# Kernel optimization log

Hardware: AMD Instinct MI355X
Metric: run time of the kernel (lower is better)

## Reference

```python
import jax, jax.numpy as jnp
from jax import lax
import numpy as np

D_MODEL = 1024
BATCH = 1
SEQ = 16384
DEPTH = 2
DEC_BATCH = 8
DEC_SEQ = 64
PAST_LEN = 1024

CHUNK = 64
HEAD_DIM = 64
A_Q_HEADS = 8
A_KV_HEADS = 2
A_GROUP = A_Q_HEADS // A_KV_HEADS
A_WINDOW = 128
A_PREV_CHUNKS = A_WINDOW // CHUNK
ROPE_THETA = 500000.0
ROPE_DIM = HEAD_DIM // 4
B_HEADS = 8
B_PREV_CHUNKS = 8
B_REACH = B_PREV_CHUNKS * CHUNK
REL_CLIP = 128
C_HEADS = 4
C_KEY_DIM = 128
C_VAL_DIM = 128
REC_BLOCK = 16
D_FF = 2816
CONV_W = 3
NORM_EPS = 1e-6
NEG_INF = -1e30

A_Q_W = A_Q_HEADS * HEAD_DIM
A_KV_W = A_KV_HEADS * HEAD_DIM
B_W = B_HEADS * HEAD_DIM
C_K_W = C_HEADS * C_KEY_DIM
C_V_W = C_HEADS * C_VAL_DIM
IN_SPLITS = (A_Q_W, A_KV_W, A_KV_W, B_W, B_W, B_W, C_K_W, C_V_W, C_K_W, C_V_W, D_MODEL, D_MODEL, D_MODEL)
IN_W = sum(IN_SPLITS)
IN_OFFSETS = tuple(int(o) for o in np.cumsum(IN_SPLITS)[:-1])


def _rmsnorm(x, g):
    xf = x.astype(jnp.float32)
    y = xf * lax.rsqrt(jnp.mean(xf * xf, axis=-1, keepdims=True) + NORM_EPS)
    return (y * g.astype(jnp.float32)).astype(x.dtype)


def _rope(x, pos):
    half = ROPE_DIM // 2
    inv_freq = ROPE_THETA ** (-jnp.arange(0, ROPE_DIM, 2, dtype=jnp.float32) / ROPE_DIM)
    ang = pos.astype(jnp.float32)[:, None] * inv_freq[None, :]
    cos = jnp.cos(ang)[None, :, None, :]
    sin = jnp.sin(ang)[None, :, None, :]
    xr = x[..., :ROPE_DIM].astype(jnp.float32)
    x1, x2 = xr[..., :half], xr[..., half:]
    rot = jnp.concatenate([x1 * cos - x2 * sin, x2 * cos + x1 * sin], axis=-1)
    return jnp.concatenate([rot.astype(x.dtype), x[..., ROPE_DIM:]], axis=-1)


def _chunk_band(x, prev):
    b, t, h, d = x.shape
    nc = t // CHUNK
    xc = x.reshape(b, nc, CHUNK, h, d)
    xp = jnp.pad(xc, ((0, 0), (prev, 0), (0, 0), (0, 0), (0, 0)))
    band = jnp.stack([xp[:, m:m + nc] for m in range(prev + 1)], axis=2)
    return band.reshape(b, nc, (prev + 1) * CHUNK, h, d)


def _band_valid(nc, prev):
    src = jnp.arange(nc)[:, None] - prev + jnp.arange(prev + 1)[None, :]
    return jnp.repeat(src >= 0, CHUNK, axis=1)


def _softmax_with_sink(s, sink):
    sink_col = jnp.broadcast_to(sink, s.shape[:-1] + (1,))
    p = jax.nn.softmax(jnp.concatenate([s, sink_col], axis=-1), axis=-1)
    return p[..., :-1]


def _rel_bias(table, rel):
    idx = jnp.clip(rel, -REL_CLIP, REL_CLIP) + REL_CLIP
    return table[:, idx].astype(jnp.float32)


def _swa_prompt(q, k, v, sinks):
    b, t = q.shape[:2]
    nc = t // CHUNK
    qc = q.reshape(b, nc, CHUNK, A_KV_HEADS, A_GROUP, HEAD_DIM)
    kb = _chunk_band(k, A_PREV_CHUNKS)
    vb = _chunk_band(v, A_PREV_CHUNKS)
    s = jnp.einsum('bnqhgd,bnkhd->bnhgqk', qc, kb).astype(jnp.float32) * (HEAD_DIM ** -0.5)
    valid = _band_valid(nc, A_PREV_CHUNKS)
    s = jnp.where(valid[None, :, None, None, None, :], s, NEG_INF)
    p = _softmax_with_sink(s, sinks.astype(jnp.float32).reshape(A_KV_HEADS, A_GROUP, 1, 1))
    o = jnp.einsum('bnhgqk,bnkhd->bnqhgd', p.astype(v.dtype), vb)
    return o.reshape(b, t, A_Q_W)


def _swa_step(q, k, v, k_cache, v_cache, sinks):
    b, t = q.shape[:2]
    kk = jnp.concatenate([k_cache.astype(k.dtype), k], axis=1)
    vv = jnp.concatenate([v_cache.astype(v.dtype), v], axis=1)
    qg = q.reshape(b, t, A_KV_HEADS, A_GROUP, HEAD_DIM)
    s = jnp.einsum('bqhgd,bkhd->bhgqk', qg, kk).astype(jnp.float32) * (HEAD_DIM ** -0.5)
    p = _softmax_with_sink(s, sinks.astype(jnp.float32).reshape(A_KV_HEADS, A_GROUP, 1, 1))
    o = jnp.einsum('bhgqk,bkhd->bqhgd', p.astype(v.dtype), vv)
    return o.reshape(b, t, A_Q_W), kk[:, t:], vv[:, t:]


def _band_prompt(q, k, v, rel_table):
    b, t = q.shape[:2]
    nc = t // CHUNK
    width = (B_PREV_CHUNKS + 1) * CHUNK
    qc = q.reshape(b, nc, CHUNK, B_HEADS, HEAD_DIM)
    kb = _chunk_band(k, B_PREV_CHUNKS)
    vb = _chunk_band(v, B_PREV_CHUNKS)
    rel = B_REACH + jnp.arange(CHUNK)[:, None] - jnp.arange(width)[None, :]
    bias = _rel_bias(rel_table, rel)
    s = jnp.einsum('bnqhd,bnkhd->bnhqk', qc, kb).astype(jnp.float32) * (HEAD_DIM ** -0.5) + bias[None, None]
    valid = _band_valid(nc, B_PREV_CHUNKS)
    s = jnp.where(valid[None, :, None, None, :], s, NEG_INF)
    p = jax.nn.softmax(s, axis=-1)
    o = jnp.einsum('bnhqk,bnkhd->bnqhd', p.astype(v.dtype), vb)
    return o.reshape(b, t, B_W)


def _band_step(q, k, v, k_cache, v_cache, rel_table):
    b, t = q.shape[:2]
    r = k_cache.shape[1]
    kk = jnp.concatenate([k_cache.astype(k.dtype), k], axis=1)
    vv = jnp.concatenate([v_cache.astype(v.dtype), v], axis=1)
    rel = (r + jnp.arange(t))[:, None] - jnp.arange(r + t)[None, :]
    bias = _rel_bias(rel_table, rel)
    s = jnp.einsum('bqhd,bkhd->bhqk', q, kk).astype(jnp.float32) * (HEAD_DIM ** -0.5) + bias[None]
    p = jax.nn.softmax(s, axis=-1)
    o = jnp.einsum('bhqk,bkhd->bqhd', p.astype(v.dtype), vv)
    return o.reshape(b, t, B_W), kk[:, t:], vv[:, t:]


def _hgrn2_scan(log_f, k, v, q, s0):
    b, t, h, dk = k.shape
    dv = v.shape[-1]
    pad = (-t) % REC_BLOCK
    n = (t + pad) // REC_BLOCK

    def blocks(a):
        a = jnp.pad(a, ((0, 0), (0, pad), (0, 0), (0, 0)))
        return a.reshape(b, n, REC_BLOCK, h, a.shape[-1]).transpose(1, 0, 3, 2, 4)

    lf, kk, vv, qq = blocks(log_f), blocks(k), blocks(v), blocks(q)
    cum = jnp.cumsum(lf, axis=3)
    last = cum[:, :, :, -1:, :]
    causal = jnp.tril(jnp.ones((REC_BLOCK, REC_BLOCK), dtype=bool))[:, :, None]
    diff = cum[:, :, :, :, None, :] - cum[:, :, :, None, :, :]
    decay = jnp.where(causal, jnp.exp(jnp.where(causal, diff, 0.0)), 0.0)
    scores = jnp.einsum('nbhtk,nbhsk,nbhtsk->nbhts', qq, kk, decay)
    o_intra = jnp.einsum('nbhts,nbhsv->nbhtv', scores, vv)
    q_dec = qq * jnp.exp(cum)
    k_dec = kk * jnp.exp(last - cum)
    blk_decay = jnp.exp(last[:, :, :, 0, :])

    def step(state, xs):
        qd, kd, vb, dec = xs
        o = jnp.einsum('bhtk,bhkv->bhtv', qd, state)
        state = dec[..., None] * state + jnp.einsum('bhtk,bhtv->bhkv', kd, vb)
        return state, o

    s_fin, o_inter = lax.scan(step, s0, (q_dec, k_dec, vv, blk_decay))
    o = (o_intra + o_inter).transpose(1, 0, 3, 2, 4).reshape(b, n * REC_BLOCK, h, dv)
    return o[:, :t], s_fin


def _hgrn2_branch(f_pre, i_in, q_pre, og, lb, c_norm, s0):
    f32 = jnp.float32
    b, t = f_pre.shape[:2]
    shp_k = (b, t, C_HEADS, C_KEY_DIM)
    lbh = lb.astype(f32).reshape(C_HEADS, C_KEY_DIM)
    z = f_pre.astype(f32).reshape(shp_k)
    log_f = jnp.logaddexp(jnp.log(lbh), jnp.log1p(-lbh) + jax.nn.log_sigmoid(z))
    k = -jnp.expm1(log_f)
    q = jax.nn.silu(q_pre.astype(f32)).reshape(shp_k)
    v = i_in.astype(f32).reshape(b, t, C_HEADS, C_VAL_DIM)
    o, s_fin = _hgrn2_scan(log_f, k, v, q, s0.astype(f32))
    o = o * lax.rsqrt(jnp.mean(o * o, axis=-1, keepdims=True) + NORM_EPS)
    o = o * c_norm.astype(f32).reshape(C_HEADS, C_VAL_DIM)
    o = o.reshape(b, t, C_V_W) * jax.nn.silu(og.astype(f32))
    return o.astype(f_pre.dtype), s_fin


def _layer(x, pos, lw, cache):
    (norm1, w_in, sinks, rel_table, lb, c_norm, wa, wb, wc, w_out,
     norm2, w_up, w_conv, b_conv, w_down) = lw
    b, t, _ = x.shape
    h = _rmsnorm(x, norm1)
    aq, ak, av, bq, bk, bv, cf, ci, cq, cog, ga, gb, gc = jnp.split(h @ w_in, IN_OFFSETS, axis=-1)
    aq = _rope(aq.reshape(b, t, A_Q_HEADS, HEAD_DIM), pos)
    ak = _rope(ak.reshape(b, t, A_KV_HEADS, HEAD_DIM), pos)
    av = av.reshape(b, t, A_KV_HEADS, HEAD_DIM)
    bq = bq.reshape(b, t, B_HEADS, HEAD_DIM)
    bk = bk.reshape(b, t, B_HEADS, HEAD_DIM)
    bv = bv.reshape(b, t, B_HEADS, HEAD_DIM)
    if cache is None:
        oa = _swa_prompt(aq, ak, av, sinks)
        ra = min(A_WINDOW, t)
        na_k, na_v = ak[:, t - ra:], av[:, t - ra:]
        ob = _band_prompt(bq, bk, bv, rel_table)
        rb = min(B_REACH, t)
        nb_k, nb_v = bk[:, t - rb:], bv[:, t - rb:]
        s0 = jnp.zeros((b, C_HEADS, C_KEY_DIM, C_VAL_DIM), jnp.float32)
        conv_prev = jnp.zeros((b, CONV_W - 1, 2 * D_FF), x.dtype)
    else:
        ca_k, ca_v, cb_k, cb_v, s0, conv_prev = cache
        oa, na_k, na_v = _swa_step(aq, ak, av, ca_k, ca_v, sinks)
        ob, nb_k, nb_v = _band_step(bq, bk, bv, cb_k, cb_v, rel_table)
    oc, nc_state = _hgrn2_branch(cf, ci, cq, cog, lb, c_norm, s0)
    mix = (jax.nn.sigmoid(ga) * (oa @ wa)
           + jax.nn.sigmoid(gb) * (ob @ wb)
           + jax.nn.sigmoid(gc) * (oc @ wc))
    x = x + mix @ w_out
    h2 = _rmsnorm(x, norm2)
    up = h2 @ w_up
    ext = jnp.concatenate([conv_prev.astype(up.dtype), up], axis=1)
    conv = b_conv
    for j in range(CONV_W):
        conv = conv + ext[:, j:j + t] * w_conv[j]
    u, g = jnp.split(conv, 2, axis=-1)
    x = x + (u * jax.nn.gelu(g)) @ w_down
    new_conv = ext[:, t:]
    return x, (na_k, na_v, nb_k, nb_v, nc_state, new_conv)


def setup_inputs(seed: int = 0) -> dict:
    key = jax.random.key(seed)
    ks = jax.random.split(key, 26)
    f32 = jnp.float32

    def nrm(k, shape, scale):
        return jax.random.normal(k, shape, f32) * scale

    ra = min(A_WINDOW, PAST_LEN)
    rb = min(B_REACH, PAST_LEN)
    return {
        'x_prompt': nrm(ks[0], (BATCH, SEQ, D_MODEL), 1.0),
        'x_sample': nrm(ks[1], (DEC_BATCH, DEC_SEQ, D_MODEL), 1.0),
        'cache_a_k': nrm(ks[2], (DEPTH, DEC_BATCH, ra, A_KV_HEADS, HEAD_DIM), 1.0),
        'cache_a_v': nrm(ks[3], (DEPTH, DEC_BATCH, ra, A_KV_HEADS, HEAD_DIM), 1.0),
        'cache_b_k': nrm(ks[4], (DEPTH, DEC_BATCH, rb, B_HEADS, HEAD_DIM), 1.0),
        'cache_b_v': nrm(ks[5], (DEPTH, DEC_BATCH, rb, B_HEADS, HEAD_DIM), 1.0),
# ... rest of the reference not shown
```

## Files before the change

### kernel.hip

```cpp
#include <hip/hip_runtime.h>
#include <hip/hip_cooperative_groups.h>
#include <cstdio>
namespace cg = cooperative_groups;

typedef unsigned short u16;
using bf16x8 = __attribute__((ext_vector_type(8))) short;
using f32x4 = __attribute__((ext_vector_type(4))) float;
#define DI __device__ __forceinline__
#define MFMA16(a, b, c) __builtin_amdgcn_mfma_f32_16x16x32_bf16((a), (b), (c), 0, 0, 0)

#ifndef PHM
#define PHM 0xFFFF
#endif
#ifndef USE_CG_SYNC
#define USE_CG_SYNC 0
#endif

constexpr int DM = 1024, TP = 16384, TS = 512, T = TP + TS, NBATCH = 8;
constexpr int INW = 7424, NIN1 = 4352;
constexpr int DFF = 2816, DFF2 = 5632;
constexpr int KA_ROWS = TP + NBATCH * 192, KB_ROWS = TP + NBATCH * 576;
constexpr int NT = 256;
constexpr float EPS = 1e-6f;
constexpr int LDS_BYTES = 73728 + 1024;

constexpr size_t OFF_BAR   = 0;
constexpr size_t OFF_ROWSQ1 = 16384;
constexpr size_t OFF_ROWSQ2 = OFF_ROWSQ1 + 67584;
constexpr size_t OFF_DECAY = OFF_ROWSQ2 + 67584;
constexpr size_t OFF_WMIX  = OFF_DECAY + 262144;
constexpr size_t W_IN_B = (size_t)INW * 1024 * 2, W_BR_B = (size_t)1024 * 512 * 2, W_OUT_B = (size_t)1024 * 1024 * 2;
constexpr size_t OFF_WIN = OFF_WMIX, OFF_WA = OFF_WIN + W_IN_B, OFF_WB = OFF_WA + W_BR_B, OFF_WC = OFF_WB + W_BR_B, OFF_WOUT = OFF_WC + W_BR_B;
constexpr size_t OFF_XB    = OFF_WOUT + W_OUT_B;
constexpr size_t OFF_ST    = OFF_XB + (size_t)T * 1024 * 2;
constexpr size_t OFF_WUP = OFF_ST, OFF_WDOWN = OFF_ST + (size_t)DFF2 * 1024 * 2;
constexpr size_t OFF_QA    = OFF_ST + (size_t)128 * 4 * 16384 * 4;
constexpr size_t PLANE = (size_t)T * 512 * 2;
constexpr size_t OFF_QB    = OFF_QA + PLANE;
constexpr size_t OFF_KA    = OFF_QB + PLANE;
constexpr size_t OFF_VTA   = OFF_KA + (size_t)KA_ROWS * 128 * 2;
constexpr size_t OFF_KB    = OFF_VTA + (size_t)KA_ROWS * 128 * 2;
constexpr size_t OFF_VTB   = OFF_KB + (size_t)KB_ROWS * 512 * 2;
constexpr size_t OFF_HF    = OFF_VTB + (size_t)KB_ROWS * 512 * 2;
constexpr size_t OFF_HI = OFF_HF + PLANE, OFF_HQ = OFF_HI + PLANE, OFF_HOG = OFF_HQ + PLANE;
constexpr size_t WS_END = OFF_HOG + PLANE;
constexpr size_t OFF_MIX = OFF_HF;
constexpr size_t OFF_ACT = OFF_QA;
static_assert(OFF_ACT + (size_t)T * DFF * 2 <= WS_END, "act fits");

constexpr size_t O_X = 0;
constexpr size_t O_AKP = (size_t)T * 1024;
constexpr size_t O_AVP = O_AKP + 32768;
constexpr size_t O_BKP = O_AVP + 32768;
constexpr size_t O_BVP = O_BKP + 524288;
constexpr size_t O_CP  = O_BVP + 524288;
constexpr size_t O_CVP = O_CP + 131072;
constexpr size_t O_AKS = O_CVP + 22528;
constexpr size_t O_AVS = O_AKS + 262144;
constexpr size_t O_BKS = O_AVS + 262144;
constexpr size_t O_BVS = O_BKS + 4194304;
constexpr size_t O_CS  = O_BVS + 4194304;
constexpr size_t O_CVS = O_CS + 1048576;
constexpr size_t O_END = O_CVS + 180224;

struct Params { const float* in[24]; float* out; unsigned char* ws; };

DI u16 f2bf(float x) { unsigned u = __float_as_uint(x); u += 0x7fffu + ((u >> 16) & 1u); return (u16)(u >> 16); }
DI float bf2f(u16 v) { return __uint_as_float(((unsigned)v) << 16); }
DI unsigned pack2(float a, float b) { return (unsigned)f2bf(a) | ((unsigned)f2bf(b) << 16); }
DI float lo_f(unsigned u) { return __uint_as_float(u << 16); }
DI float hi_f(unsigned u) { return __uint_as_float(u & 0xffff0000u); }
DI float wave_sum(float v) {
#pragma unroll
  for (int o = 32; o >= 1; o >>= 1) v += __shfl_xor(v, o, 64);
  return v;
}
DI int tidx() { int t = threadIdx.x; asm volatile("" : "+v"(t)); return t; }
DI float sigmoidf_(float x) { return 1.f / (1.f + __expf(-x)); }
DI int krowA(int tok) { if (tok < TP) return tok; int s = tok - TP; return TP + (s >> 6) * 192 + 128 + (s & 63); }
DI int krowB(int tok) { if (tok < TP) return tok; int s = tok - TP; return TP + (s >> 6) * 576 + 512 + (s & 63); }

#define XB_TMO      128
#define XB_XCNT(j)  (256  + 64 * (j))
#define XB_XSUB(j)  (1280 + 64 * (j))
#define XB_XGEN(j)  (2304 + 64 * (j))
#define XB_TOP      3328
#define XB_TOPGEN   3392
#define XCD_BAR_WORDS 3456
#define XB_SPIN_CAP (1u << 24)
#define LAS __attribute__((address_space(3)))
DI unsigned xb_ld(unsigned* p) { return __hip_atomic_load(p, __ATOMIC_RELAXED, __HIP_MEMORY_SCOPE_AGENT); }
DI unsigned xb_add(unsigned* p, unsigned v) { return __hip_atomic_fetch_add(p, v, __ATOMIC_RELAXED, __HIP_MEMORY_SCOPE_AGENT); }
DI unsigned xb_xcc_id() { return (unsigned)__builtin_amdgcn_s_getreg((3 << 11) | 20) & 0xFu; }
#define XB_SPIN(cond, bar) do { unsigned _sp = 0; while (cond) { __builtin_amdgcn_s_sleep(1); \
    if ((++_sp & 255u) == 0u) { if (xb_ld(&(bar)[XB_TMO])) break; if (_sp > XB_SPIN_CAP) { atomicAdd(&(bar)[XB_TMO], 1u); break; } } } } while (0)
// ... 225 lines not shown
  }
}

DI void p1_tile(const Params& p, int l, int rt, int ct, char* smem) {
  const int tid = tidx();
  unsigned char* ws = p.ws;
  float* Ct = (float*)smem; float* rs = (float*)(smem + 73728);
  const float* rowsq1 = (const float*)(ws + OFF_ROWSQ1);
  const int row0 = rt * 128;
  if (tid < 128) rs[tid] = rsqrtf(rowsq1[row0 + tid] * (1.f / 1024.f) + EPS);
  f32x4 acc[4][4];
  gemm_tile<4>(acc, (const u16*)(ws + OFF_XB), 1024, row0, 0, T, (const u16*)(ws + OFF_WIN) + (size_t)ct * 128 * 1024, 1024, 1024, smem);
  acc_to_lds<4>(acc, Ct, rs);
  int kind, cb;
  u16* dst; int dstw;
  bool isB = false; int hplane = 0;
  if (ct < 4)       { kind = 0; cb = ct * 128;        dst = (u16*)(ws + OFF_QA); dstw = 512; }
  else if (ct == 4) { kind = 1; cb = 0;               dst = (u16*)(ws + OFF_KA); dstw = 128; }
  else if (ct == 5) { kind = 2; cb = 0;               dst = (u16*)(ws + OFF_VTA); dstw = 128; }
  else if (ct < 10) { kind = 3; cb = (ct - 6) * 128;  dst = (u16*)(ws + OFF_QB); dstw = 512; isB = true; }
  else if (ct < 14) { kind = 4; cb = (ct - 10) * 128; dst = (u16*)(ws + OFF_KB); dstw = 512; isB = true; }
  else if (ct < 18) { kind = 2; cb = (ct - 14) * 128; dst = (u16*)(ws + OFF_VTB); dstw = 512; isB = true; }
  else { kind = 3; hplane = (ct - 18) >> 2; cb = ((ct - 18) & 3) * 128; dst = (u16*)(ws + OFF_HF + (size_t)hplane * PLANE); dstw = 512; }
  const bool rope = (kind == 0 || kind == 1);
  const bool iskv = (kind == 1 || kind == 2 || kind == 4);
  const int R = isB ? 512 : 128;
  float* cache_p = nullptr; float* cache_s = nullptr;
  if (iskv) {
    const bool isv = (kind == 2);
    cache_p = p.out + (isB ? (isv ? O_BVP : O_BKP) : (isv ? O_AVP : O_AKP)) + (size_t)l * R * dstw;
    cache_s = p.out + (isB ? (isv ? O_BVS : O_BKS) : (isv ? O_AVS : O_AKS)) + (size_t)l * 8 * R * dstw;
  }
#pragma unroll 1
  for (int i = 0; i < 4; ++i) {
    const int item = tid + NT * i; const int r = item >> 3, g = item & 7;
    const int tok = row0 + r;
    float v[16];
#pragma unroll
    for (int q = 0; q < 4; ++q) { const float4 t4 = *(const float4*)(Ct + r * CTS + g * 16 + q * 4); v[q * 4] = t4.x; v[q * 4 + 1] = t4.y; v[q * 4 + 2] = t4.z; v[q * 4 + 3] = t4.w; }
    if (rope && (g & 3) == 0) {
      const float pos = (float)(tok < TP ? tok : 1024 + ((tok - TP) & 63));
#pragma unroll
      for (int d = 0; d < 8; ++d) {
        const float invf = exp2f(-(float)d * (18.931568569324174f / 8.f));
        float sn, cs; sincosf(pos * invf, &sn, &cs);
        const float x1 = v[d], x2 = v[d + 8];
        v[d] = x1 * cs - x2 * sn; v[d + 8] = x2 * cs + x1 * sn;
      }
    }
    const int col = cb + g * 16;
    if (kind != 2) {
      size_t drow;
      if (kind == 1) drow = (size_t)krowA(tok); else if (kind == 4) drow = (size_t)krowB(tok); else drow = (size_t)tok;
      u16* d = dst + drow * dstw + col;
      *(uint4*)d = make_uint4(pack2(v[0], v[1]), pack2(v[2], v[3]), pack2(v[4], v[5]), pack2(v[6], v[7]));
      *(uint4*)(d + 8) = make_uint4(pack2(v[8], v[9]), pack2(v[10], v[11]), pack2(v[12], v[13]), pack2(v[14], v[15]));
    }
    if (iskv) {
      float* cd = nullptr;
      if (tok < TP) { if (tok >= TP - R) cd = cache_p + (size_t)(tok - (TP - R)) * dstw + col; }
      else { const int s = tok - TP; cd = cache_s + ((size_t)(s >> 6) * R + (R - 64) + (s & 63)) * dstw + col; }
      if (cd) {
#pragma unroll
        for (int q = 0; q < 4; ++q) *(float4*)(cd + q * 4) = make_float4(v[q * 4], v[q * 4 + 1], v[q * 4 + 2], v[q * 4 + 3]);
      }
    }
  }
  if (kind == 2) {
    const int ROWS = isB ? KB_ROWS : KA_ROWS;
#pragma unroll 1
    for (int i = 0; i < 8; ++i) {
      const int item = tid + NT * i; const int g8 = item & 15, c = item >> 4;
      float v[8];
#pragma unroll
      for (int q = 0; q < 8; ++q) v[q] = Ct[(g8 * 8 + q) * CTS + c];
      const int tok = row0 + g8 * 8;
      const int kr = isB ? krowB(tok) : krowA(tok);
      *(uint4*)(dst + (size_t)(cb + c) * ROWS + kr) = make_uint4(pack2(v[0], v[1]), pack2(v[2], v[3]), pack2(v[4], v[5]), pack2(v[6], v[7]));
    }
  }
  __syncthreads();
}

template <int NG, bool ISB>
DI void attn_item(const Params& p, int l, int sc, int h, char* smem) {
  const int lane = tidx() & 63, wid = tidx() >> 6, fr = lane & 15, fq = lane >> 4;
  constexpr int KW = ISB ? 512 : 128;
  constexpr int KROWS = ISB ? KB_ROWS : KA_ROWS;
  constexpr int R = ISB ? 512 : 128;
  u16* Q = (u16*)(p.ws + (ISB ? OFF_QB : OFF_QA));
  const u16* Kp = (const u16*)(p.ws + (ISB ? OFF_KB : OFF_KA));
  const u16* Vt = (const u16*)(p.ws + (ISB ? OFF_VTB : OFF_VTA));
  int tokq0, kband0, firstblk;
  if (sc < 256) { tokq0 = sc * 64; kband0 = sc * 64 - R; firstblk = kband0 < 0 ? ((-kband0) >> 4) : 0; }
  else { const int b = sc - 256; tokq0 = TP + b * 64; kband0 = TP + b * (R + 64); firstblk = 0; }
  const int hk = ISB ? h : (h >> 2);
  const int qrow = tokq0 + wid * 16 + fr;
  bf16x8 qf[2];
#pragma unroll
  for (int kk = 0; kk < 2; ++kk) qf[kk] = *(const bf16x8*)(Q + (size_t)qrow * 512 + h * 64 + kk * 32 + fq * 8);
  const float* table = (const float*)smem;
  float tconst = 0.f;
  if (ISB) {
    const float* gt = p.in[11] + (size_t)(l * 8 + h) * 257;
    float* tw = (float*)smem;
    const int t_ = tidx();
    __syncthreads();
    tw[t_] = gt[t_]; if (t_ == 0) tw[256] = gt[256];
    __syncthreads();
    tconst = table[256];
  }
  const int qi = wid * 16 + fr;
  float m_run, l_run;
  if (ISB) { m_run = -1e30f; l_run = 0.f; } else { m_run = p.in[10][l * 8 + h]; l_run = 1.f; }
  f32x4 o[4];
#pragma unroll
  for (int d = 0; d < 4; ++d) o[d] = f32x4{0.f, 0.f, 0.f, 0.f};
#pragma unroll 1
  for (int g = 0; g < NG; ++g) {
    const int fb = firstblk - g * 12;
    if (fb >= 12) continue;
    const int kb0 = kband0 + g * 192;
    f32x4 s[12];
#pragma unroll
    for (int blk = 0; blk < 12; ++blk) {
      f32x4 a = {0.f, 0.f, 0.f, 0.f};
      if (blk == 6) asm volatile("" ::: "memory");
      if (blk >= fb) {
        const u16* kr = Kp + (size_t)(kb0 + blk * 16 + fr) * KW + hk * 64 + fq * 8;
        const bf16x8 k0 = *(const bf16x8*)kr, k1 = *(const bf16x8*)(kr + 32);
        a = MFMA16(k0, qf[0], a); a = MFMA16(k1, qf[1], a);
      }
      s[blk] = a;
    }
    float mx = -1e30f;
#pragma unroll
    for (int blk = 0; blk < 12; ++blk) {
#pragma unroll
      for (int j = 0; j < 4; ++j) {
        float v = s[blk][j] * 0.125f;
        if (ISB) {
          if (g < 2) v += tconst;
          else { int rel = 128 + qi - (blk * 16 + fq * 4 + j); rel = rel < -128 ? -128 : (rel > 128 ? 128 : rel); v += table[rel + 128]; }
        }
        if (blk < fb) v = -1e30f;
        s[blk][j] = v; mx = fmaxf(mx, v);
      }
    }
    mx = fmaxf(mx, __shfl_xor(mx, 16, 64)); mx = fmaxf(mx, __shfl_xor(mx, 32, 64));
    const float m_new = fmaxf(m_run, mx);
    const float scale = __expf(m_run - m_new);
    m_run = m_new;
    float sum = 0.f;
#pragma unroll
    for (int blk = 0; blk < 12; ++blk)
#pragma unroll
      for (int j = 0; j < 4; ++j) { const float e = __expf(s[blk][j] - m_new); s[blk][j] = e; sum += e; }
    sum += __shfl_xor(sum, 16, 64); sum += __shfl_xor(sum, 32, 64);
    l_run = l_run * scale + sum;
#pragma unroll
    for (int d = 0; d < 4; ++d) { o[d][0] *= scale; o[d][1] *= scale; o[d][2] *= scale; o[d][3] *= scale; }
#pragma unroll
    for (int pp = 0; pp < 6; ++pp) {
      if (pp == 2 || pp == 4) asm volatile("" ::: "memory");
      if (2 * pp >= fb) {
        uint4 pk = make_uint4(pack2(s[2 * pp][0], s[2 * pp][1]), pack2(s[2 * pp][2], s[2 * pp][3]),
                              pack2(s[2 * pp + 1][0], s[2 * pp + 1][1]), pack2(s[2 * pp + 1][2], s[2 * pp + 1][3]));
        const bf16x8 pb = __builtin_bit_cast(bf16x8, pk);
#pragma unroll
        for (int d = 0; d < 4; ++d) {
          const u16* vr = Vt + (size_t)(hk * 64 + d * 16 + fr) * KROWS + kb0 + pp * 32 + fq * 4;
          const uint2 lo = *(const uint2*)vr, hi = *(const uint2*)(vr + 16);
          const bf16x8 va = __builtin_bit_cast(bf16x8, make_uint4(lo.x, lo.y, hi.x, hi.y));
          o[d] = MFMA16(va, pb, o[d]);
        }
      }
    }
  }
  const float inv = 1.f / l_run;
#pragma unroll
  for (int d = 0; d < 4; ++d)
    *(uint2*)(Q + (size_t)qrow * 512 + h * 64 + d * 16 + fq * 4) = make_uint2(pack2(o[d][0] * inv, o[d][1] * inv), pack2(o[d][2] * inv, o[d][3] * inv));
}

constexpr int HS = 20;
template <bool OUT>
DI void hgrn_item(const Params& p, int l, int cidx, int h, char* smem) {
  const int tid = tidx(), v = tid & 127, half = tid >> 7;
  unsigned char* ws = p.ws;
  float* qdT = (float*)smem;
  float* kdT = qdT + 128 * HS;
  float* kpT = kdT + 128 * HS;
  float* vS = kpT + 128 * HS;
  float* ob0 = vS + 2048;
  float* AsT = ob0 + 4096;
  float* tot = AsT + 256;
  float* dec = tot + 256;
  const u16* Hf = (const u16*)(ws + OFF_HF); const u16* Hi = (const u16*)(ws + OFF_HI);
  u16* Hq = (u16*)(ws + OFF_HQ); const u16* Hog = (const u16*)(ws + OFF_HOG);
  const bool sample = OUT && cidx >= 128;
  const int tok_base = sample ? TP + (cidx - 128) * 64 : cidx * 128;
  const int nsb = sample ? 4 : 8;
  float lb = 0.f;
  { const int k = tid & 127; if (l == 1) lb = sigmoidf_(p.in[12][512 + h * 128 + k] - p.in[12][h * 128 + k]); }
  float S[64];
  if (OUT) {
    const float* s0 = sample ? p.in[6] + ((size_t)(l * 8 + (cidx - 128)) * 4 + h) * 16384
                             : (const float*)(ws + OFF_ST) + ((size_t)cidx * 4 + h) * 16384;
    const float* ps = s0 + (size_t)(half * 64) * 128 + v;
#pragma unroll
    for (int kk = 0; kk < 64; ++kk) {
      if ((kk & 7) == 0) asm volatile("" : "+v"(ps));
      S[kk] = ps[(kk & 7) * 128];
      if ((kk & 7) == 7) ps += 8 * 128;
    }
  } else {
#pragma unroll
    for (int kk = 0; kk < 64; ++kk) S[kk] = 0.f;
  }
  float lastsum = 0.f;
#pragma unroll 1
  for (int sb = 0; sb < nsb; ++sb) {
    const int tok0 = tok_base + sb * 16;
    __syncthreads();
    float lf[8], kk8[8], q8[8];
    {
      const int k = v;
      float run = 0.f;
#pragma unroll
      for (int i = 0; i < 8; ++i) {
        const size_t off = (size_t)(tok0 + half * 8 + i) * 512 + h * 128 + k;
        const float z = bf2f(Hf[off]);
        const float e = __expf(-fabsf(z));
        const float sp = 1.f / (1.f + e);
        const float sig = z >= 0.f ? sp : e * sp;
        const float nsig = z >= 0.f ? e * sp : sp;
        float lfi;
        if (lb > 0.f) lfi = __logf(lb + (1.f - lb) * sig);
        else lfi = fminf(z, 0.f) - log1pf(e);
        run += lfi; lf[i] = run;
        kk8[i] = (1.f - lb) * nsig;
        if (OUT) { const float qp = bf2f(Hq[off]); q8[i] = qp * sigmoidf_(qp); } else q8[i] = 0.f;
        vS[(half * 8 + i) * 128 + k] = bf2f(Hi[off]);
      }
      tot[half * 128 + k] = run;
    }
    __syncthreads();
    {
      const int k = v;
      const float t0 = tot[k], t1 = tot[128 + k];
      const float last = t0 + t1, base = half ? t0 : 0.f;
      float qd[8], kd[8], kp[8];
#pragma unroll
      for (int i = 0; i < 8; ++i) {
        const float cum = base + lf[i];
        qd[i] = q8[i] * __expf(cum);
        kd[i] = kk8[i] * __expf(last - cum);
        kp[i] = kk8[i] * __expf(fminf(-cum, 80.f));
      }
      float* d0 = kdT + k * HS + half * 8;
      *(float4*)d0 = make_float4(kd[0], kd[1], kd[2], kd[3]); *(float4*)(d0 + 4) = make_float4(kd[4], kd[5], kd[6], kd[7]);
      if (OUT) {
        float* d1 = qdT + k * HS + half * 8; float* d2 = kpT + k * HS + half * 8;
        *(float4*)d1 = make_float4(qd[0], qd[1], qd[2], qd[3]); *(float4*)(d1 + 4) = make_float4(qd[4], qd[5], qd[6], qd[7]);
        *(float4*)d2 = make_float4(kp[0], kp[1], kp[2], kp[3]); *(float4*)(d2 + 4) = make_float4(kp[4], kp[5], kp[6], kp[7]);
// ... 205 lines not shown

DI float gelu_tanh(float g) { const float u = 0.7978845608028654f * (g + 0.044715f * g * g * g); return 0.5f * g * (1.f + tanhf(u)); }
DI void p7_tile(const Params& p, int l, int rt, int ct, char* smem) {
  const int tid = tidx();
  unsigned char* ws = p.ws;
  float* Ct = (float*)smem; float* rs = (float*)(smem + 73728);
  const float* rowsq2 = (const float*)(ws + OFF_ROWSQ2);
  const bool sample = rt >= 131;
  const int base = sample ? TP + (rt - 131) * 128 : rt * 126 - 2;
  const int lo = sample ? TP : 0, hi = sample ? T : TP;
  __syncthreads();
  if (tid < 128) { const int g = base + tid; rs[tid] = (g >= lo && g < hi) ? rsqrtf(rowsq2[g] * (1.f / 1024.f) + EPS) : 0.f; }
  f32x4 acc[4][4];
  gemm_tile<4>(acc, (const u16*)(ws + OFF_XB), 1024, base, lo, hi, (const u16*)(ws + OFF_WUP) + (size_t)ct * 128 * 1024, 1024, 1024, smem);
  acc_to_lds<4>(acc, Ct, rs);
  const float* wconv = p.in[20] + (size_t)l * 3 * DFF2; const float* bconv = p.in[21] + (size_t)l * DFF2;
  const float* cstate = p.in[7] + (size_t)l * 8 * 2 * DFF2;
  u16* act = (u16*)(ws + OFF_ACT);
#pragma unroll 1
  for (int i = 0; i < 16; ++i) {
    const int item = tid + NT * i; const int r = item >> 5, jp = item & 31;
    const int tok = base + r;
    bool valid; int bi = 0, ti = 2;
    if (sample) { valid = true; bi = (tok - TP) >> 6; ti = (tok - TP) & 63; }
    else valid = (r >= 2) && (tok < TP);
    if (!valid) continue;
    float cv[4];
#pragma unroll
    for (int q = 0; q < 2; ++q) {
#pragma unroll
      for (int ug = 0; ug < 2; ++ug) {
        const int jc = jp * 2 + q;
        const int lc = jc + ug * 64;
        const int oc = ug * DFF + ct * 64 + jc;
        const float u2 = Ct[r * CTS + lc];
        const float u1 = (ti >= 1) ? Ct[(r - 1) * CTS + lc] : cstate[((size_t)bi * 2 + 1) * DFF2 + oc];
        const float u0 = (ti >= 2) ? Ct[(r - 2) * CTS + lc] : cstate[((size_t)bi * 2 + ti) * DFF2 + oc];
        cv[q * 2 + ug] = bconv[oc] + wconv[oc] * u0 + wconv[DFF2 + oc] * u1 + wconv[2 * DFF2 + oc] * u2;
        if (!sample) { if (tok >= TP - 2) p.out[O_CVP + ((size_t)l * 2 + (tok - (TP - 2))) * DFF2 + oc] = u2; }
        else if (ti >= 62) p.out[O_CVS + (((size_t)l * 8 + bi) * 2 + (ti - 62)) * DFF2 + oc] = u2;
      }
    }
    *(unsigned*)(act + (size_t)tok * DFF + ct * 64 + jp * 2) = pack2(cv[0] * gelu_tanh(cv[1]), cv[2] * gelu_tanh(cv[3]));
  }
  __syncthreads();
}

DI void final_norm(const Params& p) {
  const int lane = tidx() & 63, wid = tidx() >> 6;
  const float* rowsq1 = (const float*)(p.ws + OFF_ROWSQ1);
  for (int it = blockIdx.x; it < T / 4; it += gridDim.x) {
    const int row = it * 4 + wid;
    const float rstd = rsqrtf(rowsq1[row] * (1.f / 1024.f) + EPS);
#pragma unroll
    for (int i = 0; i < 4; ++i) {
      const int c = (i * 64 + lane) * 4;
      float4 v = *(float4*)(p.out + (size_t)row * 1024 + c);
      const float4 g = *(const float4*)(p.in[23] + c);
      v.x *= rstd * g.x; v.y *= rstd * g.y; v.z *= rstd * g.z; v.w *= rstd * g.w;
      *(float4*)(p.out + (size_t)row * 1024 + c) = v;
    }
  }
}

__global__ void __launch_bounds__(NT, 2) fwd_megakernel(Params p) {
  extern __shared__ __attribute__((aligned(16))) char smem[];
  cg::grid_group grid = cg::this_grid();
#if USE_CG_SYNC
#define GSYNC() grid.sync()
#else
  __shared__ uint4 xb_words;
  if (threadIdx.x == 0) xb_words = make_uint4(0u, 0u, 0u, 0u);
  __syncthreads();
  XcdBarrier xb = xcd_barrier_post((unsigned*)(p.ws + OFF_BAR), (volatile LAS unsigned*)&xb_words);
  grid.sync();
#define GSYNC() xcd_barrier(xb)
#endif
  const int G = gridDim.x, bid = blockIdx.x;
  unsigned char* ws = p.ws;
  if (PHM & 1) phase0(p, smem);
  GSYNC();
  for (int l = 0; l < 2; ++l) {
    if (PHM & 2) cache_to_kv(p, l);
    if (PHM & 2) for (int it = bid; it < 132 * 34; it += G) p1_tile(p, l, it % 132, it / 132, smem);
    { float* rq2 = (float*)(ws + OFF_ROWSQ2); for (int i = bid * NT + threadIdx.x; i < T; i += G * NT) rq2[i] = 0.f; }
    GSYNC();
    for (int it = bid; it < 264 * 8 + 512 + 264 * 8; it += G) {
      if (it < 2112) { if (PHM & 4) attn_item<3, true>(p, l, it >> 3, it & 7, smem); }
      else if (it < 2624) { const int j = it - 2112; if (PHM & 8) hgrn_item<false>(p, l, j >> 2, j & 3, smem); }
      else { const int j = it - 2624; if (PHM & 16) attn_item<1, false>(p, l, j >> 3, j & 7, smem); }
    }
    GSYNC();
    if (PHM & 32) hgrn_scan(p, l);
    GSYNC();
    if (PHM & 64) for (int it = bid; it < 136 * 4; it += G) hgrn_item<true>(p, l, it >> 2, it & 3, smem);
    GSYNC();
    if (PHM & 128) for (int it = bid; it < NCONV_FFN; it += G) conv_wffn_item(p, l, it, smem);
    if (PHM & 256) for (int it = bid; it < 132 * 16; it += G) p5_tile(p, l, it % 132, it / 132, smem);
    GSYNC();
    { float* rq1 = (float*)(ws + OFF_ROWSQ1); for (int i = bid * NT + threadIdx.x; i < T; i += G * NT) rq1[i] = 0.f; }
    if (PHM & 512) for (int it = bid; it < 132 * 8; it += G)
      resid_tile(p, (const u16*)(ws + OFF_MIX), 1024, (const u16*)(ws + OFF_WOUT), 1024, (float*)(ws + OFF_ROWSQ2), it % 132, it / 132, smem);
    GSYNC();
    if (PHM & 1024) for (int it = bid; it < 135 * 44; it += G) p7_tile(p, l, it % 135, it / 135, smem);
    GSYNC();
    if (l == 0) for (int it = bid; it < NCONV_MIX; it += G) conv_wmix_item(p, 1, it, smem);
    if (PHM & 2048) for (int it = bid; it < 132 * 8; it += G)
      resid_tile(p, (const u16*)(ws + OFF_ACT), DFF, (const u16*)(ws + OFF_WDOWN), DFF, (float*)(ws + OFF_ROWSQ1), it % 132, it / 132, smem);
    GSYNC();
  }
  final_norm(p);
}

extern "C" void kernel_launch(void* const* d_in, const int* in_sizes, int n_in, void* d_out, int out_size,
                              void* d_ws, size_t ws_size, hipStream_t stream) {
  static int grid_blocks = 0;
  if (!grid_blocks) {
    int dev = 0, cus = 0, per_cu = 0;
    hipGetDevice(&dev);
    hipDeviceGetAttribute(&cus, hipDeviceAttributeMultiprocessorCount, dev);
    hipFuncSetAttribute((const void*)fwd_megakernel, hipFuncAttributeMaxDynamicSharedMemorySize, LDS_BYTES);
    hipOccupancyMaxActiveBlocksPerMultiprocessor(&per_cu, (const void*)fwd_megakernel, NT, LDS_BYTES);
    if (per_cu < 1) per_cu = 1;
    if (per_cu > 2) per_cu = 2;
    grid_blocks = cus * per_cu;
    if (ws_size < WS_END || (size_t)out_size < O_END || n_in < 24)
      fprintf(stderr, "kernel_launch: unexpected sizes ws=%zu need=%zu out=%d need=%zu n_in=%d\n", ws_size, (size_t)WS_END, out_size, (size_t)O_END, n_in);
  }
  Params p{};
  for (int i = 0; i < 24; ++i) p.in[i] = (const float*)d_in[i];
  p.out = (float*)d_out; p.ws = (unsigned char*)d_ws;
  hipMemsetAsync((char*)d_ws + OFF_BAR, 0, 16384, stream);
  void* args[] = {&p};
  hipError_t e = hipLaunchCooperativeKernel((const void*)fwd_megakernel, dim3(grid_blocks), dim3(NT), args, LDS_BYTES, stream);
  if (e != hipSuccess) fprintf(stderr, "cooperative launch failed: %s (grid %d)\n", hipGetErrorString(e), grid_blocks);
}
```

Baseline: 4.710 ms.

## Stage attention K/V tiles in LDS and share across GQA query heads

```diff
diff --git a/kernel.hip b/kernel.hip
--- a/kernel.hip
+++ b/kernel.hip
@@ -11,6 +11,9 @@
 
 #ifndef PHM
 #define PHM 0xFFFF
+#endif
+#ifndef DBL
+#define DBL 0
 #endif
 #ifndef USE_CG_SYNC
 #define USE_CG_SYNC 0
@@ -402,9 +405,12 @@
   __syncthreads();
 }
 
-template <int NG, bool ISB>
-DI void attn_item(const Params& p, int l, int sc, int h, char* smem) {
-  const int lane = tidx() & 63, wid = tidx() >> 6, fr = lane & 15, fq = lane >> 4;
+constexpr int AT_KS = 2048;
+constexpr int AT_VS = AT_KS + 192 * 144;
+template <bool ISB>
+DI void attn_item(const Params& p, int l, int sc, int hh, char* smem) {
+  constexpr int NG = ISB ? 3 : 1, NQH = ISB ? 1 : 4;
+  const int tid = tidx(), lane = tid & 63, wid = tid >> 6, fr = lane & 15, fq = lane >> 4;
   constexpr int KW = ISB ? 512 : 128;
   constexpr int KROWS = ISB ? KB_ROWS : KA_ROWS;
   constexpr int R = ISB ? 512 : 128;
@@ -414,93 +420,122 @@
   int tokq0, kband0, firstblk;
   if (sc < 256) { tokq0 = sc * 64; kband0 = sc * 64 - R; firstblk = kband0 < 0 ? ((-kband0) >> 4) : 0; }
   else { const int b = sc - 256; tokq0 = TP + b * 64; kband0 = TP + b * (R + 64); firstblk = 0; }
-  const int hk = ISB ? h : (h >> 2);
+  const int hk = hh;
   const int qrow = tokq0 + wid * 16 + fr;
-  bf16x8 qf[2];
-#pragma unroll
-  for (int kk = 0; kk < 2; ++kk) qf[kk] = *(const bf16x8*)(Q + (size_t)qrow * 512 + h * 64 + kk * 32 + fq * 8);
   const float* table = (const float*)smem;
   float tconst = 0.f;
+  __syncthreads();
   if (ISB) {
-    const float* gt = p.in[11] + (size_t)(l * 8 + h) * 257;
+    const float* gt = p.in[11] + (size_t)(l * 8 + hh) * 257;
     float* tw = (float*)smem;
-    const int t_ = tidx();
-    __syncthreads();
-    tw[t_] = gt[t_]; if (t_ == 0) tw[256] = gt[256];
-    __syncthreads();
-    tconst = table[256];
+    tw[tid] = gt[tid]; if (tid < 64) tw[256 + tid] = gt[256];
   }
   const int qi = wid * 16 + fr;
-  float m_run, l_run;
-  if (ISB) { m_run = -1e30f; l_run = 0.f; } else { m_run = p.in[10][l * 8 + h]; l_run = 1.f; }
+  const float* eb = table + (65 + qi - fq * 4);
+  float m_run = -1e30f, l_run = 0.f;
   f32x4 o[4];
 #pragma unroll
   for (int d = 0; d < 4; ++d) o[d] = f32x4{0.f, 0.f, 0.f, 0.f};
+  bf16x8 qf[2];
+  if (NQH == 1) {
+#pragma unroll
+    for (int kk = 0; kk < 2; ++kk) qf[kk] = *(const bf16x8*)(Q + (size_t)qrow * 512 + hh * 64 + kk * 32 + fq * 8);
+  }
 #pragma unroll 1
   for (int g = 0; g < NG; ++g) {
     const int fb = firstblk - g * 12;
     if (fb >= 12) continue;
     const int kb0 = kband0 + g * 192;
-    f32x4 s[12];
-#pragma unroll
-    for (int blk = 0; blk < 12; ++blk) {
-      f32x4 a = {0.f, 0.f, 0.f, 0.f};
-      if (blk == 6) asm volatile("" ::: "memory");
-      if (blk >= fb) {
-        const u16* kr = Kp + (size_t)(kb0 + blk * 16 + fr) * KW + hk * 64 + fq * 8;
-        const bf16x8 k0 = *(const bf16x8*)kr, k1 = *(const bf16x8*)(kr + 32);
-        a = MFMA16(k0, qf[0], a); a = MFMA16(k1, qf[1], a);
-      }
-      s[blk] = a;
-    }
-    float mx = -1e30f;
-#pragma unroll
-    for (int blk = 0; blk < 12; ++blk) {
-#pragma unroll
-      for (int j = 0; j < 4; ++j) {
-        float v = s[blk][j] * 0.125f;
-        if (ISB) {
-          if (g < 2) v += tconst;
-          else { int rel = 128 + qi - (blk * 16 + fq * 4 + j); rel = rel < -128 ? -128 : (rel > 128 ? 128 : rel); v += table[rel + 128]; }
+    if (g > 0) __syncthreads();
+#pragma unroll
+    for (int i = 0; i < 6; ++i) {
+      const int c = tid + NT * i;
+      { const int row = c >> 3, ch = c & 7;
+        if (row >= fb * 16) *(uint4*)(smem + AT_KS + row * 144 + ch * 16) = *(const uint4*)(Kp + (size_t)(kb0 + row) * KW + hk * 64 + ch * 8); }
+      { const int row = c / 24, ch = c - row * 24;
+        if (ch * 8 >= fb * 16) *(uint4*)(smem + AT_VS + row * 400 + ch * 16) = *(const uint4*)(Vt + (size_t)(hk * 64 + row) * KROWS + kb0 + ch * 8); }
+    }
+    __syncthreads();
+    if (ISB && g == 0) tconst = table[256];
+#pragma unroll 1
+    for (int qh = 0; qh < NQH; ++qh) {
+      const int h = ISB ? hh : hh * 4 + qh;
+      if (NQH > 1) {
+#pragma unroll
+        for (int kk = 0; kk < 2; ++kk) qf[kk] = *(const bf16x8*)(Q + (size_t)qrow * 512 + h * 64 + kk * 32 + fq * 8);
+        m_run = p.in[10][l * 8 + h]; l_run = 1.f;
+#pragma unroll
+        for (int d = 0; d < 4; ++d) o[d] = f32x4{0.f, 0.f, 0.f, 0.f};
+      }
+      f32x4 s[12];
+#pragma unroll
+      for (int blk = 0; blk < 12; ++blk) {
+        f32x4 a = {0.f, 0.f, 0.f, 0.f};
+        if ((blk & 3) == 0) asm volatile("" ::: "memory");
+        if (blk >= fb) {
+          const char* kr = smem + AT_KS + (blk * 16 + fr) * 144 + fq * 16;
+          const bf16x8 k0 = *(const bf16x8*)kr, k1 = *(const bf16x8*)(kr + 64);
+          a = MFMA16(k0, qf[0], a); a = MFMA16(k1, qf[1], a);
         }
-        if (blk < fb) v = -1e30f;
-        s[blk][j] = v; mx = fmaxf(mx, v);
-      }
-    }
-    mx = fmaxf(mx, __shfl_xor(mx, 16, 64)); mx = fmaxf(mx, __shfl_xor(mx, 32, 64));
-    const float m_new = fmaxf(m_run, mx);
-    const float scale = __expf(m_run - m_new);
-    m_run = m_new;
-    float sum = 0.f;
-#pragma unroll
-    for (int blk = 0; blk < 12; ++blk)
-#pragma unroll
-      for (int j = 0; j < 4; ++j) { const float e = __expf(s[blk][j] - m_new); s[blk][j] = e; sum += e; }
-    sum += __shfl_xor(sum, 16, 64); sum += __shfl_xor(sum, 32, 64);
-    l_run = l_run * scale + sum;
-#pragma unroll
-    for (int d = 0; d < 4; ++d) { o[d][0] *= scale; o[d][1] *= scale; o[d][2] *= scale; o[d][3] *= scale; }
-#pragma unroll
-    for (int pp = 0; pp < 6; ++pp) {
-      if (pp == 2 || pp == 4) asm volatile("" ::: "memory");
-      if (2 * pp >= fb) {
-        uint4 pk = make_uint4(pack2(s[2 * pp][0], s[2 * pp][1]), pack2(s[2 * pp][2], s[2 * pp][3]),
-                              pack2(s[2 * pp + 1][0], s[2 * pp + 1][1]), pack2(s[2 * pp + 1][2], s[2 * pp + 1][3]));
-        const bf16x8 pb = __builtin_bit_cast(bf16x8, pk);
-#pragma unroll
-        for (int d = 0; d < 4; ++d) {
-          const u16* vr = Vt + (size_t)(hk * 64 + d * 16 + fr) * KROWS + kb0 + pp * 32 + fq * 4;
-          const uint2 lo = *(const uint2*)vr, hi = *(const uint2*)(vr + 16);
-          const bf16x8 va = __builtin_bit_cast(bf16x8, make_uint4(lo.x, lo.y, hi.x, hi.y));
-          o[d] = MFMA16(va, pb, o[d]);
+        s[blk] = a;
+      }
+      float mx = -1e30f;
+#pragma unroll
+      for (int blk = 0; blk < 12; ++blk) {
+#pragma unroll
+        for (int j = 0; j < 4; ++j) {
+          float v = s[blk][j] * 0.125f;
+          if (ISB) {
+            if (g < 2) v += tconst;
+            else v += eb[191 - (blk * 16 + j)];
+          }
+          if (blk < fb) v = -1e30f;
+          s[blk][j] = v; mx = fmaxf(mx, v);
         }
       }
-    }
-  }
-  const float inv = 1.f / l_run;
-#pragma unroll
-  for (int d = 0; d < 4; ++d)
-    *(uint2*)(Q + (size_t)qrow * 512 + h * 64 + d * 16 + fq * 4) = make_uint2(pack2(o[d][0] * inv, o[d][1] * inv), pack2(o[d][2] * inv, o[d][3] * inv));
+      mx = fmaxf(mx, __shfl_xor(mx, 16, 64)); mx = fmaxf(mx, __shfl_xor(mx, 32, 64));
+      const float m_new = fmaxf(m_run, mx);
+      const float scale = __expf(m_run - m_new);
+      m_run = m_new;
+      float sum = 0.f;
+#pragma unroll
+      for (int blk = 0; blk < 12; ++blk)
+#pragma unroll
+        for (int j = 0; j < 4; ++j) { const float e = __expf(s[blk][j] - m_new); s[blk][j] = e; sum += e; }
+      sum += __shfl_xor(sum, 16, 64); sum += __shfl_xor(sum, 32, 64);
+      l_run = l_run * scale + sum;
+#pragma unroll
+      for (int d = 0; d < 4; ++d) { o[d][0] *= scale; o[d][1] *= scale; o[d][2] *= scale; o[d][3] *= scale; }
+#pragma unroll
+      for (int pp = 0; pp < 6; ++pp) {
+        if ((pp & 1) == 0) asm volatile("" ::: "memory");
+        if (2 * pp >= fb) {
+          uint4 pk = make_uint4(pack2(s[2 * pp][0], s[2 * pp][1]), pack2(s[2 * pp][2], s[2 * pp][3]),
+                                pack2(s[2 * pp + 1][0], s[2 * pp + 1][1]), pack2(s[2 * pp + 1][2], s[2 * pp + 1][3]));
+          const bf16x8 pb = __builtin_bit_cast(bf16x8, pk);
+#pragma unroll
+          for (int d = 0; d < 4; ++d) {
+            const char* vr = smem + AT_VS + (d * 16 + fr) * 400 + (pp * 32 + fq * 4) * 2;
+            const uint2 lo = *(const uint2*)vr, hi = *(const uint2*)(vr + 32);
+            const bf16x8 va = __builtin_bit_cast(bf16x8, make_uint4(lo.x, lo.y, hi.x, hi.y));
+            o[d] = MFMA16(va, pb, o[d]);
+          }
+        }
+      }
+      if (NQH > 1) {
+        const float inv = 1.f / l_run;
+#pragma unroll
+        for (int d = 0; d < 4; ++d)
+          *(uint2*)(Q + (size_t)qrow * 512 + h * 64 + d * 16 + fq * 4) = make_uint2(pack2(o[d][0] * inv, o[d][1] * inv), pack2(o[d][2] * inv, o[d][3] * inv));
+      }
+    }
+  }
+  if (NQH == 1) {
+    const float inv = 1.f / l_run;
+#pragma unroll
+    for (int d = 0; d < 4; ++d)
+      *(uint2*)(Q + (size_t)qrow * 512 + hh * 64 + d * 16 + fq * 4) = make_uint2(pack2(o[d][0] * inv, o[d][1] * inv), pack2(o[d][2] * inv, o[d][3] * inv));
+  }
 }
 
 constexpr int HS = 20;
@@ -872,13 +907,14 @@
   GSYNC();
   for (int l = 0; l < 2; ++l) {
     if (PHM & 2) cache_to_kv(p, l);
+    for (int rep = 0; rep < ((DBL & 1) ? 2 : 1); ++rep)
     if (PHM & 2) for (int it = bid; it < 132 * 34; it += G) p1_tile(p, l, it % 132, it / 132, smem);
     { float* rq2 = (float*)(ws + OFF_ROWSQ2); for (int i = bid * NT + threadIdx.x; i < T; i += G * NT) rq2[i] = 0.f; }
     GSYNC();
-    for (int it = bid; it < 264 * 8 + 512 + 264 * 8; it += G) {
-      if (it < 2112) { if (PHM & 4) attn_item<3, true>(p, l, it >> 3, it & 7, smem); }
+    for (int it = bid; it < 264 * 8 + 512 + 264 * 2; it += G) {
+      if (it < 2112) { if (PHM & 4) attn_item<true>(p, l, it >> 3, it & 7, smem); }
       else if (it < 2624) { const int j = it - 2112; if (PHM & 8) hgrn_item<false>(p, l, j >> 2, j & 3, smem); }
-      else { const int j = it - 2624; if (PHM & 16) attn_item<1, false>(p, l, j >> 3, j & 7, smem); }
+      else { const int j = it - 2624; if (PHM & 16) attn_item<false>(p, l, j >> 1, j & 1, smem); }
     }
     GSYNC();
     if (PHM & 32) hgrn_scan(p, l);
@@ -886,12 +922,14 @@
     if (PHM & 64) for (int it = bid; it < 136 * 4; it += G) hgrn_item<true>(p, l, it >> 2, it & 3, smem);
     GSYNC();
     if (PHM & 128) for (int it = bid; it < NCONV_FFN; it += G) conv_wffn_item(p, l, it, smem);
+    for (int rep = 0; rep < ((DBL & 2) ? 2 : 1); ++rep)
     if (PHM & 256) for (int it = bid; it < 132 * 16; it += G) p5_tile(p, l, it % 132, it / 132, smem);
     GSYNC();
     { float* rq1 = (float*)(ws + OFF_ROWSQ1); for (int i = bid * NT + threadIdx.x; i < T; i += G * NT) rq1[i] = 0.f; }
     if (PHM & 512) for (int it = bid; it < 132 * 8; it += G)
       resid_tile(p, (const u16*)(ws + OFF_MIX), 1024, (const u16*)(ws + OFF_WOUT), 1024, (float*)(ws + OFF_ROWSQ2), it % 132, it / 132, smem);
     GSYNC();
+    for (int rep = 0; rep < ((DBL & 4) ? 2 : 1); ++rep)
     if (PHM & 1024) for (int it = bid; it < 135 * 44; it += G) p7_tile(p, l, it % 135, it / 135, smem);
     GSYNC();
     if (l == 0) for (int it = bid; it < NCONV_MIX; it += G) conv_wmix_item(p, 1, it, smem);
```

Result: faster. 4.416 ms (-6.2%).
